# Kernel optimization log

Measured on AMD Instinct MI355X. Metric: run time of the kernel, lower is better.

The kernel has to match this reference:

```python
"""Hybrid decoder layer: parallel token mixers merged by per-channel sigmoid gates, then a squared-ReLU MLP.

Inputs:  x (BATCH, SEQ, D_MODEL) float32, mem (BATCH, 256, D_MODEL) float32,
         positions (BATCH, SEQ) int32 absolute token positions, plus per-layer parameters
         stacked on a leading DEPTH axis.
Output:  (BATCH, SEQ, D_MODEL) residual stream after DEPTH layers.

Per layer:
  h = RMSNorm(x)
  one combined projection h @ W_in -> columns for: dilated-attention q/k/v (3 head groups),
      DSA q/k/v, DSA indexer q/k/head-weights, memory-attention q, 3 branch gate logits
  branch A: LongNet-style causal dilated sliding-window attention, groups (128,1),(512,4),(2048,16),
            group outputs combined per head slot with weights = softmax denominators
  branch B: DSA sparse attention: indexer I[t,s] = sum_h w[t,h] relu(q_idx[t,h].k_idx[s]),
            top-k admissible causal keys gathered per query
  branch C: cross-attention (4 heads) into 256 memory tokens
  x = x + W_o( sum_b sigmoid(gate_b(h)) * (branch_b @ W_b) )
  x = x + W_2 relu(RMSNorm(x) @ W_1)^2
"""
import jax, jax.numpy as jnp
from jax import lax

D_MODEL = 1024
BATCH = 8
SEQ = 8192
DEPTH = 1

HEAD_DIM = 64
ROT_DIM = HEAD_DIM // 4
ROPE_THETA = 500000.0
DIL_GROUPS = ((128, 1), (512, 4), (2048, 16))
HEADS_PER_DIL_GROUP = 2
N_DIL_HEADS = HEADS_PER_DIL_GROUP * len(DIL_GROUPS)
DSA_Q_HEADS = 6
DSA_KV_HEADS = 2
DSA_TOPK_MAX = 256
IDX_HEADS = 8
IDX_DIM = 64
MEM_LEN = 256
MEM_HEADS = 4
N_BRANCHES = 3
D_FF = 4 * D_MODEL
Q_BLOCK = 128
EPS = 1e-6

DIL_W = N_DIL_HEADS * HEAD_DIM
DIL_OUT_W = HEADS_PER_DIL_GROUP * HEAD_DIM
DSA_Q_W = DSA_Q_HEADS * HEAD_DIM
DSA_KV_W = DSA_KV_HEADS * HEAD_DIM
IDX_Q_W = IDX_HEADS * IDX_DIM
MEM_Q_W = MEM_HEADS * HEAD_DIM
GATE_W = N_BRANCHES * D_MODEL
IN_SPLITS = (DIL_W, DIL_W, DIL_W, DSA_Q_W, DSA_KV_W, DSA_KV_W, IDX_Q_W, IDX_DIM, IDX_HEADS, MEM_Q_W, GATE_W)
IN_COLS = DIL_W * 3 + DSA_Q_W + DSA_KV_W * 2 + IDX_Q_W + IDX_DIM + IDX_HEADS + MEM_Q_W + GATE_W


def rms_norm(x, g):
    xf = x.astype(jnp.float32)
    y = xf * lax.rsqrt(jnp.mean(xf * xf, axis=-1, keepdims=True) + EPS)
    return (y * g.astype(jnp.float32)).astype(x.dtype)


def rotary(x, pos):
    half = ROT_DIM // 2
    inv = jnp.power(jnp.float32(ROPE_THETA), -jnp.arange(half, dtype=jnp.float32) / half)
    ang = pos.astype(jnp.float32)[..., None] * inv
    cos = jnp.cos(ang)[:, :, None, :]
    sin = jnp.sin(ang)[:, :, None, :]
    xr = x[..., :ROT_DIM].astype(jnp.float32)
    x1, x2 = xr[..., :half], xr[..., half:]
    rot = jnp.concatenate([x1 * cos - x2 * sin, x2 * cos + x1 * sin], axis=-1).astype(x.dtype)
    return jnp.concatenate([rot, x[..., ROT_DIM:]], axis=-1)


def split_heads(t, n, dh=HEAD_DIM):
    return t.reshape(t.shape[:-1] + (n, dh))


def dilated_window_attention(q, k, v, window, dilation):
    """Causal dilated window: query t attends keys t - j*dilation, j = 0..window/dilation.
    Keys are gathered by stride: residue class r = t mod dilation forms a subsequence on which the
    pattern is a plain causal band of width span = window/dilation, evaluated in banded blocks.
    q,k,v (B,S,H,dh) -> out (B,S,H,dh), lse (B,S,H) float32."""
    b, s, h, dh = q.shape
    span = window // dilation
    m = s // dilation
    nblk = -(-m // span)
    mp = nblk * span

    def to_sub(t):
        t = t.reshape(b, m, dilation, h, dh).transpose(0, 2, 1, 3, 4)
        return jnp.pad(t, ((0, 0), (0, 0), (0, mp - m), (0, 0), (0, 0)))

    def band(t):
        tp = jnp.pad(to_sub(t), ((0, 0), (0, 0), (span, 0), (0, 0), (0, 0)))
        tp = tp.reshape(b, dilation, nblk + 1, span, h, dh)
        return jnp.concatenate([tp[:, :, :-1], tp[:, :, 1:]], axis=3)

    qs = to_sub(q).reshape(b, dilation, nblk, span, h, dh)
    kb, vb = band(k), band(v)
    sc = jnp.einsum('brnqhd,brnkhd->brnhqk', qs, kb).astype(jnp.float32) * (dh ** -0.5)
    qi = jnp.arange(span)[:, None]
    kj = jnp.arange(2 * span)[None, :]
    dist = span + qi - kj
    in_band = (dist >= 0) & (dist <= span)
    blk = jnp.arange(nblk)[:, None, None]
    mask = in_band[None] & ((blk > 0) | (kj >= span)[None])
    sc = jnp.where(mask[None, None, :, None], sc, -jnp.inf)
    lse = jax.nn.logsumexp(sc, axis=-1)
    p = jnp.exp(sc - lse[..., None]).astype(v.dtype)
    o = jnp.einsum('brnhqk,brnkhd->brnqhd', p, vb)
    o = o.reshape(b, dilation, mp, h, dh)[:, :, :m].transpose(0, 2, 1, 3, 4).reshape(b, s, h, dh)
    lse = lse.transpose(0, 1, 2, 4, 3).reshape(b, dilation, mp, h)[:, :, :m]
    lse = lse.transpose(0, 2, 1, 3).reshape(b, s, h)
    return o, lse


def dsa_attention(q, k, v, qi, ki, wi):
    """q (B,S,HQ,dh), k/v (B,S,HKV,dh), qi (B,S,HI,dI), ki (B,S,dI), wi (B,S,HI) -> (B,S,HQ*dh)."""
    b, s, hq, dh = q.shape
    hkv = k.shape[2]
    grp = hq // hkv
    topk = min(DSA_TOPK_MAX, s // 4)
    nblk = s // Q_BLOCK
    key_pos = jnp.arange(s)
    gather = jax.vmap(lambda a, i: a[i])

    def blocks(t):
        return t.reshape((b, nblk, Q_BLOCK) + t.shape[2:]).swapaxes(0, 1)

    def one_block(args):
        n, qb, qib, wib = args
        t = n * Q_BLOCK + jnp.arange(Q_BLOCK)
        isc = jax.nn.relu(jnp.einsum('bqhd,bsd->bqhs', qib, ki))
        iscore = jnp.einsum('bqhs,bqh->bqs', isc, wib).astype(jnp.float32)
        causal = key_pos[None, :] <= t[:, None]
        iscore = jnp.where(causal[None], iscore, -jnp.inf)
        _, sel = lax.top_k(iscore, topk)
        valid = sel <= t[None, :, None]
        ks = gather(k, sel)
        vs = gather(v, sel)
        qg = qb.reshape(b, Q_BLOCK, hkv, grp, dh)
        sc = jnp.einsum('bqcgd,bqkcd->bqcgk', qg, ks).astype(jnp.float32) * (dh ** -0.5)
        sc = jnp.where(valid[:, :, None, None, :], sc, -jnp.inf)
        p = jax.nn.softmax(sc, axis=-1).astype(v.dtype)
        o = jnp.einsum('bqcgk,bqkcd->bqcgd', p, vs)
        return o.reshape(b, Q_BLOCK, hq * dh)

    out = lax.map(one_block, (jnp.arange(nblk), blocks(q), blocks(qi), blocks(wi)))
    return out.swapaxes(0, 1).reshape(b, s, hq * dh)


def memory_attention(qc, mem, g_mem, w_mem_kv, g_qc, g_kc):
    b, s = qc.shape[0], qc.shape[1]
    q = rms_norm(split_heads(qc, MEM_HEADS), g_qc)
    kv = (rms_norm(mem, g_mem) @ w_mem_kv).reshape(b, mem.shape[1], 2, MEM_HEADS, HEAD_DIM)
    km = rms_norm(kv[:, :, 0], g_kc)
    vm = kv[:, :, 1]
    sc = jnp.einsum('bshd,bmhd->bhsm', q, km).astype(jnp.float32) * (HEAD_DIM ** -0.5)
    p = jax.nn.softmax(sc, axis=-1).astype(vm.dtype)
    return jnp.einsum('bhsm,bmhd->bshd', p, vm).reshape(b, s, MEM_Q_W)


def hybrid_layer(x, mem, positions, g_mix, g_mem, w_in, g_qa, g_ka, g_qb, g_kb, g_qc, g_kc,
                 w_mem_kv, w_a, w_b, w_c, w_o, g_mlp, w_1, w_2):
    b, s, d = x.shape
    h = rms_norm(x, g_mix)
    proj = h @ w_in
    offs = []
    acc = 0
    for w in IN_SPLITS[:-1]:
        acc += w
        offs.append(acc)
    qa, ka, va, qb, kb, vb, qi, ki, wi, qc, gl = jnp.split(proj, offs, axis=-1)

    qa = rotary(rms_norm(split_heads(qa, N_DIL_HEADS), g_qa), positions)
    ka = rotary(rms_norm(split_heads(ka, N_DIL_HEADS), g_ka), positions)
    va = split_heads(va, N_DIL_HEADS)
    n_g = len(DIL_GROUPS)
    qa = qa.reshape(b, s, n_g, HEADS_PER_DIL_GROUP, HEAD_DIM)
    ka = ka.reshape(b, s, n_g, HEADS_PER_DIL_GROUP, HEAD_DIM)
    va = va.reshape(b, s, n_g, HEADS_PER_DIL_GROUP, HEAD_DIM)
    outs, lses = [], []
    for gi, (win, dil) in enumerate(DIL_GROUPS):
        o_g, l_g = dilated_window_attention(qa[:, :, gi], ka[:, :, gi], va[:, :, gi], win, dil)
        outs.append(o_g)
        lses.append(l_g)
    o_a = jnp.stack(outs, axis=2)
    alpha = jax.nn.softmax(jnp.stack(lses, axis=2), axis=2)
    y_a = (alpha[..., None].astype(o_a.dtype) * o_a).sum(axis=2).reshape(b, s, DIL_OUT_W) @ w_a

    qb = rotary(rms_norm(split_heads(qb, DSA_Q_HEADS), g_qb), positions)
    kb = rotary(rms_norm(split_heads(kb, DSA_KV_HEADS), g_kb), positions)
    vb = split_heads(vb, DSA_KV_HEADS)
    qi = rotary(split_heads(qi, IDX_HEADS, IDX_DIM), positions)
    ki = rotary(ki[:, :, None, :], positions)[:, :, 0]
    wi = wi * ((IDX_HEADS ** -0.5) * (IDX_DIM ** -0.5))
    y_b = dsa_attention(qb, kb, vb, qi, ki, wi) @ w_b

    y_c = memory_attention(qc, mem, g_mem, w_mem_kv, g_qc, g_kc) @ w_c

    gates = jax.nn.sigmoid(gl.astype(jnp.float32)).astype(x.dtype).reshape(b, s, N_BRANCHES, d)
    merged = gates[:, :, 0] * y_a + gates[:, :, 1] * y_b + gates[:, :, 2] * y_c
    x = x + merged @ w_o

    u = rms_norm(x, g_mlp) @ w_1
    return x + jnp.square(jax.nn.relu(u)) @ w_2


def setup_inputs(seed: int = 0) -> dict:
    key = jax.random.key(seed)
    ks = jax.random.split(key, 24)
    f32 = jnp.float32

    def nrm(k, shape, fan_in):
        return jax.random.normal(k, shape, f32) * (fan_in ** -0.5)

    def gain(k, shape):
        return 1.0 + 0.02 * jax.random.normal(k, shape, f32)

    x = jax.random.normal(ks[0], (BATCH, SEQ, D_MODEL), f32)
    mem = jax.random.normal(ks[1], (BATCH, MEM_LEN, D_MODEL), f32)
    offset = jax.random.randint(ks[2], (BATCH, 1), 0, 4096, dtype=jnp.int32)
    positions = offset + jnp.arange(SEQ, dtype=jnp.int32)[None, :]
    L = DEPTH
    return {
        "x": x,
        "mem": mem,
        "positions": positions,
        "g_mix": gain(ks[3], (L, D_MODEL)),
        "g_mem": gain(ks[4], (L, D_MODEL)),
        "w_in": nrm(ks[5], (L, D_MODEL, IN_COLS), D_MODEL),
        "g_qa": gain(ks[6], (L, HEAD_DIM)),
        "g_ka": gain(ks[7], (L, HEAD_DIM)),
        "g_qb": gain(ks[8], (L, HEAD_DIM)),
        "g_kb": gain(ks[9], (L, HEAD_DIM)),
        "g_qc": gain(ks[10], (L, HEAD_DIM)),
        "g_kc": gain(ks[11], (L, HEAD_DIM)),
        "w_mem_kv": nrm(ks[12], (L, D_MODEL, 2 * MEM_HEADS * HEAD_DIM), D_MODEL),
        "w_a": nrm(ks[13], (L, DIL_OUT_W, D_MODEL), DIL_OUT_W),
        "w_b": nrm(ks[14], (L, DSA_Q_W, D_MODEL), DSA_Q_W),
        "w_c": nrm(ks[15], (L, MEM_Q_W, D_MODEL), MEM_Q_W),
        "w_o": nrm(ks[16], (L, D_MODEL, D_MODEL), D_MODEL),
        "g_mlp": gain(ks[17], (L, D_MODEL)),
        "w_1": nrm(ks[18], (L, D_MODEL, D_FF), D_MODEL),
        "w_2": nrm(ks[19], (L, D_FF, D_MODEL), D_FF),
    }


def reference(x, mem, positions, g_mix, g_mem, w_in, g_qa, g_ka, g_qb, g_kb, g_qc, g_kc,
              w_mem_kv, w_a, w_b, w_c, w_o, g_mlp, w_1, w_2):
    for i in range(DEPTH):
        x = hybrid_layer(x, mem, positions, g_mix[i], g_mem[i], w_in[i], g_qa[i], g_ka[i],
                         g_qb[i], g_kb[i], g_qc[i], g_kc[i], w_mem_kv[i], w_a[i], w_b[i],
                         w_c[i], w_o[i], g_mlp[i], w_1[i], w_2[i])
    return x
```

## Files before the change

kernel.hip:

```cpp
#include <hip/hip_runtime.h>
#include <hip/hip_cooperative_groups.h>
#include <cstdio>
#include <cstdint>
namespace cg = cooperative_groups;
namespace pg8 {
#define PG8_LAS __attribute__((address_space(3)))
typedef unsigned short bf16_t;
typedef short bf16x8 __attribute__((ext_vector_type(8)));
typedef float f32x4 __attribute__((ext_vector_type(4)));
typedef unsigned u32x4 __attribute__((ext_vector_type(4)));
constexpr int BM = 256, BK = 64, HALF = 128, HTB = HALF * BK * 2  , STAGE_BYTES = 8 * HTB, NXCD = 8, WGM = 8;

__host__ __device__ __forceinline__ int lds_byte(int r, int c) { const int st = (r >> 4) * 2 + (c >> 5), rr = r & 15, cc = c & 31, ob = rr * 64 + cc * 2; return st * 1024 + (ob ^ (((ob >> 9) & 1) << 5)); }
__host__ __device__ __forceinline__ void stage_rc(int b, int& R, int& C) { const int st = b / 1024, sb = b % 1024, swz = sb ^ (((sb >> 9) & 1) << 5); R = (st >> 1) * 16 + swz / 64; C = (st & 1) * 32 + (swz % 64) / 2; }
__host__ __device__ __forceinline__ int perm32(int rho) { const int n = rho >> 4, i = rho & 15; return 8 * (i >> 2) + 4 * n + (i & 3); }

struct Unit { int pm, pn; };
struct Gemm { const bf16_t* A; const bf16_t* Bt; int M, N, K; };

struct StaticOrder {
    int nM, nN, nwg, G, c;
    __host__ __device__ void init(int M, int N, int G_, int c_) { nM = M / BM; nN = N / BM; nwg = nM * nN; G = G_; c = c_; }
    __host__ __device__ bool next(int i, Unit& u) const {
        const long L = (long)i * G + c; if (L >= nwg) return false;
        int wgid = (int)L; { const int q = nwg / NXCD, r = nwg % NXCD, xcd = wgid % NXCD, off = wgid / NXCD; wgid = (xcd < r ? xcd * (q + 1) : r * (q + 1) + (xcd - r) * q) + off; }
        const int nig = WGM * nN, gid = wgid / nig, fm = gid * WGM, gsz = (nM - fm) < WGM ? (nM - fm) : WGM;
        u.pm = fm + ((wgid % nig) % gsz); u.pn = (wgid % nig) / gsz; return true;
    }
    __device__ __forceinline__ void a_ready(const Unit&) const {}
    __device__ __forceinline__ void done(const Unit&) const {}
};

__device__ __forceinline__ unsigned cvt_pk_bf16(float lo, float hi) { unsigned r; asm volatile("v_cvt_pk_bf16_f32 %0, %1, %2" : "=v"(r) : "v"(lo), "v"(hi)); return r; }
typedef unsigned u32x2 __attribute__((ext_vector_type(2)));
__device__ __forceinline__ float bf_lo(unsigned w) { return __uint_as_float(w << 16); }
__device__ __forceinline__ float bf_hi(unsigned w) { return __uint_as_float(w & 0xffff0000u); }
__device__ __forceinline__ float sigmoidf_(float x) { return __builtin_amdgcn_rcpf(1.0f + __expf(-x)); }
struct EpiProj {
    static constexpr bool PERM = true, AFTER_DRAIN = false;
    bf16_t* Pq; bf16_t* G;
    __device__ __forceinline__ void operator()(const f32x4 (&acc)[2][2][4][2], const Unit& u, int wr, int wc, int fr, int fq) const {
        const bool gate = u.pn >= 11;
        bf16_t* base = gate ? G : Pq; const int ldc = gate ? 3072 : 2816;
        const int colt = (gate ? u.pn - 11 : u.pn) * BM;
        const int row0 = u.pm * BM + wr * 64 + fr, col0 = colt + wc * 32 + 8 * fq;
#pragma unroll
        for (int ai = 0; ai < 2; ++ai)
#pragma unroll
            for (int m = 0; m < 4; ++m) { bf16_t* rowp = base + (size_t)(row0 + ai * HALF + m * 16) * ldc + col0;
#pragma unroll
                for (int bj = 0; bj < 2; ++bj) { f32x4 v0 = acc[ai][bj][m][0], v1 = acc[ai][bj][m][1];
                    if (gate) { v0 = (f32x4){sigmoidf_(v0[0]), sigmoidf_(v0[1]), sigmoidf_(v0[2]), sigmoidf_(v0[3])}; v1 = (f32x4){sigmoidf_(v1[0]), sigmoidf_(v1[1]), sigmoidf_(v1[2]), sigmoidf_(v1[3])}; }
                    u32x4 w; w.x = cvt_pk_bf16(v0[0], v0[1]); w.y = cvt_pk_bf16(v0[2], v0[3]); w.z = cvt_pk_bf16(v1[0], v1[1]); w.w = cvt_pk_bf16(v1[2], v1[3]);
                    *(u32x4*)(rowp + bj * HALF) = w; } }
    }
};
template <int ACT> struct EpiBf16 {
    static constexpr bool PERM = true, AFTER_DRAIN = false;
    bf16_t* O; int ldc;
    __device__ __forceinline__ void operator()(const f32x4 (&acc)[2][2][4][2], const Unit& u, int wr, int wc, int fr, int fq) const {
        const int row0 = u.pm * BM + wr * 64 + fr, col0 = u.pn * BM + wc * 32 + 8 * fq;
#pragma unroll
        for (int ai = 0; ai < 2; ++ai)
#pragma unroll
            for (int m = 0; m < 4; ++m) { bf16_t* rowp = O + (size_t)(row0 + ai * HALF + m * 16) * ldc + col0;
#pragma unroll
                for (int bj = 0; bj < 2; ++bj) { f32x4 v0 = acc[ai][bj][m][0], v1 = acc[ai][bj][m][1];
                    if (ACT == 1) {
#pragma unroll
                        for (int e = 0; e < 4; ++e) { const float a = fmaxf(v0[e], 0.f), b = fmaxf(v1[e], 0.f); v0[e] = a * a; v1[e] = b * b; } }
                    u32x4 w; w.x = cvt_pk_bf16(v0[0], v0[1]); w.y = cvt_pk_bf16(v0[2], v0[3]); w.z = cvt_pk_bf16(v1[0], v1[1]); w.w = cvt_pk_bf16(v1[2], v1[3]);
                    *(u32x4*)(rowp + bj * HALF) = w; } }
    }
};
template <int MODE> struct EpiGate {
    static constexpr bool PERM = false, AFTER_DRAIN = false;
    const bf16_t* G; int gofs; bf16_t* merged;
    __device__ __forceinline__ void operator()(const f32x4 (&acc)[2][2][4][2], const Unit& u, int wr, int wc, int fr, int fq) const {
#pragma unroll
        for (int ai = 0; ai < 2; ++ai)
#pragma unroll
            for (int m = 0; m < 4; ++m) { const size_t r = (size_t)(u.pm * BM + ai * HALF + wr * 64 + m * 16 + fr);
#pragma unroll
                for (int bj = 0; bj < 2; ++bj)
#pragma unroll
                    for (int n = 0; n < 2; ++n) { const int c = u.pn * BM + bj * HALF + wc * 32 + n * 16 + 4 * fq;
                        const u32x2 gw = *(const u32x2*)(G + r * 3072 + gofs + c);
                        f32x4 v = acc[ai][bj][m][n]; v[0] *= bf_lo(gw.x); v[1] *= bf_hi(gw.x); v[2] *= bf_lo(gw.y); v[3] *= bf_hi(gw.y);
                        u32x2* mp = (u32x2*)(merged + r * 1024 + c);
                        if (MODE >= 1) { const u32x2 pw = *mp; v[0] += bf_lo(pw.x); v[1] += bf_hi(pw.x); v[2] += bf_lo(pw.y); v[3] += bf_hi(pw.y); }
                        u32x2 w; w.x = cvt_pk_bf16(v[0], v[1]); w.y = cvt_pk_bf16(v[2], v[3]); *mp = w; } }
    }
};
struct EpiRes {
    static constexpr bool PERM = false, AFTER_DRAIN = false;
    const float* base; float* out;
    __device__ __forceinline__ void operator()(const f32x4 (&acc)[2][2][4][2], const Unit& u, int wr, int wc, int fr, int fq) const {
#pragma unroll
        for (int ai = 0; ai < 2; ++ai)
#pragma unroll
            for (int m = 0; m < 4; ++m) { const size_t r = (size_t)(u.pm * BM + ai * HALF + wr * 64 + m * 16 + fr);
#pragma unroll
                for (int bj = 0; bj < 2; ++bj)
#pragma unroll
                    for (int n = 0; n < 2; ++n) { const int c = u.pn * BM + bj * HALF + wc * 32 + n * 16 + 4 * fq;
                        const f32x4 bs = *(const f32x4*)(base + r * 1024 + c); *(f32x4*)(out + r * 1024 + c) = bs + acc[ai][bj][m][n]; } }
    }
};
template <class Epi, class Sched, bool ALIGN_EPI = false, bool SP2 = false>
__device__ __forceinline__ void gemm_phase(PG8_LAS unsigned char* lds, const Gemm g, const Sched& S, const Epi& E) {
    int tid_l = threadIdx.x; asm volatile("" : "+v"(tid_l));
    const int tid = tid_l, wid = __builtin_amdgcn_readfirstlane(tid >> 6), lane = tid & 63, wr = wid >> 2, wc = wid & 3, fr = lane & 15, fq = lane >> 4;
    const int K = g.K, nt = K / BK;
    unsigned voffA[2], voffB[2];
#pragma unroll
    for (int i = 0; i < 2; ++i) { int R, C; stage_rc(tid * 16 + i * 8192, R, C); const int Rb = Epi::PERM ? ((R & ~31) + perm32(R & 31)) : R;
        voffA[i] = (unsigned)(R * K + C) * 2u; voffB[i] = (unsigned)(Rb * K + C) * 2u; }
    const size_t kstep = (size_t)(BK * 2);
    const size_t hstep = (size_t)HALF * K * 2;
    const size_t tstep = 2 * hstep;
    const unsigned ldsw = (unsigned)wid * 1024u;
    const int aoff = lds_byte(wr * 64 + fr, fq * 8), boff = lds_byte(wc * 32 + fr, fq * 8);
#define PG8_SA(b, h) (((b) * 2 + (h)) * HTB)
#define PG8_SB(b, h) ((4 + (b) * 2 + (h)) * HTB)
#define PG8_STAGE(bufoff, gbase, voff) do { _Pragma("unroll") for (int _i = 0; _i < 2; ++_i) \
        __builtin_amdgcn_global_load_lds((const unsigned*)((const char*)(gbase) + (voff)[_i]), (PG8_LAS unsigned*)(lds + (bufoff) + ldsw + _i * 8192), 16, 0, 0); } while (0)
#define PG8_LDA(dst, b, h) do { _Pragma("unroll") for (int m = 0; m < 4; ++m) _Pragma("unroll") for (int k = 0; k < 2; ++k) dst[m][k] = *(const PG8_LAS bf16x8*)(lds + PG8_SA(b, h) + aoff + m * 2048 + k * 1024); } while (0)
#define PG8_LDB(dst, b, h) do { _Pragma("unroll") for (int n = 0; n < 2; ++n) _Pragma("unroll") for (int k = 0; k < 2; ++k) dst[n][k] = *(const PG8_LAS bf16x8*)(lds + PG8_SB(b, h) + boff + n * 2048 + k * 1024); } while (0)
#define PG8_MMA(ai, bj, At, Bt) do { __builtin_amdgcn_s_setprio(1); _Pragma("unroll") for (int m = 0; m < 4; ++m) _Pragma("unroll") for (int n = 0; n < 2; ++n) _Pragma("unroll") for (int k = 0; k < 2; ++k) \
        acc[ai][bj][m][n] = __builtin_amdgcn_mfma_f32_16x16x32_bf16(Bt[n][k], At[m][k], acc[ai][bj][m][n], 0, 0, 0); __builtin_amdgcn_s_setprio(0); } while (0)
#define PG8_WAIT_V(n) asm volatile("s_waitcnt vmcnt(" #n ")" ::: "memory")
#define PG8_WAIT_L(n) asm volatile("s_waitcnt lgkmcnt(" #n ")" ::: "memory")
#define PG8_BAR __builtin_amdgcn_s_barrier()
#define PG8_SCHED __builtin_amdgcn_sched_barrier(0)
    Unit cur, nxt; int ui = 0;
    if (!S.next(0, cur)) return;
    f32x4 acc[2][2][4][2];
#pragma unroll
    for (int a = 0; a < 2; ++a)
#pragma unroll
        for (int b = 0; b < 2; ++b)
#pragma unroll
            for (int m = 0; m < 4; ++m)
#pragma unroll
                for (int n = 0; n < 2; ++n) acc[a][b][m][n] = (f32x4){0.f, 0.f, 0.f, 0.f};
    bf16x8 At[4][2], B0[2][2], B1[2][2];
    const char* cA = (const char*)g.A + (size_t)cur.pm * tstep; const char* cB = (const char*)g.Bt + (size_t)cur.pn * tstep;
    S.a_ready(cur);
    if constexpr (SP2) {
        PG8_STAGE(PG8_SB(0, 0), cB, voffB); PG8_STAGE(PG8_SB(0, 1), cB + hstep, voffB); PG8_STAGE(PG8_SA(0, 0), cA, voffA); PG8_STAGE(PG8_SA(0, 1), cA + hstep, voffA);
        if (wr == 1) PG8_BAR;
        PG8_WAIT_V(2); PG8_BAR;
        PG8_STAGE(PG8_SB(1, 0), cB + kstep, voffB); PG8_STAGE(PG8_SA(1, 0), cA + kstep, voffA); PG8_STAGE(PG8_SB(1, 1), cB + hstep + kstep, voffB);
        PG8_WAIT_V(6); PG8_BAR;
    } else {
        PG8_STAGE(PG8_SB(0, 0), cB, voffB); PG8_STAGE(PG8_SA(0, 0), cA, voffA); PG8_STAGE(PG8_SB(0, 1), cB + hstep, voffB); PG8_STAGE(PG8_SA(0, 1), cA + hstep, voffA);
        if (wr == 1) PG8_BAR;
        PG8_WAIT_V(4); PG8_BAR;
        PG8_STAGE(PG8_SB(1, 0), cB + kstep, voffB); PG8_STAGE(PG8_SA(1, 0), cA + kstep, voffA); PG8_STAGE(PG8_SB(1, 1), cB + hstep + kstep, voffB);
        PG8_WAIT_V(6); PG8_BAR;
    }
    for (;;) {
        const bool has_next = S.next(ui + 1, nxt);
        const char* nA = has_next ? (const char*)g.A + (size_t)nxt.pm * tstep : cA; const char* nB = has_next ? (const char*)g.Bt + (size_t)nxt.pn * tstep : cB;
        for (int t = 0; t < nt; t += 2) {
            const bool last = (t == nt - 2);
            const char* a1 = cA + (size_t)(t + 1) * kstep;
            const char* a2 = last ? nA : cA + (size_t)(t + 2) * kstep; const char* b2 = last ? nB : cB + (size_t)(t + 2) * kstep;
            const char* a3 = a2 + kstep; const char* b3 = b2 + kstep;
            if (last && has_next) S.a_ready(nxt);
            if constexpr (SP2) {
            PG8_LDB(B0, 0, 0); PG8_LDB(B1, 0, 1); PG8_SCHED; PG8_LDA(At, 0, 0); PG8_STAGE(PG8_SA(1, 1), a1 + hstep, voffA);
            PG8_WAIT_V(8); PG8_WAIT_L(0); PG8_BAR; PG8_MMA(0, 0, At, B0); PG8_MMA(0, 1, At, B1); PG8_BAR; PG8_SCHED;
            PG8_LDA(At, 0, 1); PG8_STAGE(PG8_SB(0, 0), b2, voffB); PG8_STAGE(PG8_SB(0, 1), b2 + hstep, voffB); PG8_STAGE(PG8_SA(0, 0), a2, voffA);
// ... 306 lines not shown
    LAS unsigned char* kwr = wl + r8 * KROWE + ch8 * 16; LAS unsigned char* vwr = wl + 4608 + r8 * VROWE + ch8 * 16;
    const LAS unsigned char* krd = wl + qi * KROWE + hi * 16;
    const LAS unsigned char* vrd = wl + 4608 + (4 * hi + ((lane & 15) >> 2)) * VROWE + (((lane >> 4) & 1) * 16 + 4 * (lane & 3)) * 2;
    const size_t tokrow = (size_t)b * SEQ + qb * 32 + qi;
    bf16x8 qf[4];
#pragma unroll
    for (int ks = 0; ks < 4; ++ks) qf[ks] = *(const bf16x8*)(Pq + tokrow * NQ + C_QC + head * 64 + 16 * ks + 8 * hi);
    f32x16 o0, o1;
#pragma unroll
    for (int i = 0; i < 16; ++i) { o0[i] = 0.f; o1[i] = 0.f; }
    float l = 0.f;
    const bf16* Mb = MKV + (size_t)b * MEML * 512;
    u32x4 kgA[4], kgB[4], vgA[4], vgB[4];
#define MM_LOAD(kg_, vg_, kb_) do { _Pragma("unroll") for (int i = 0; i < 4; ++i) { const bf16* row_ = Mb + (size_t)(32 * (kb_) + 8 * i + r8) * 512 + head * 64 + ch8 * 8; \
        kg_[i] = *(const u32x4*)(row_); vg_[i] = *(const u32x4*)(row_ + 256); } } while (0)
#define MM_COMP(kg_, vg_) do { \
        _Pragma("unroll") for (int i = 0; i < 4; ++i) { *(LAS u32x4*)(kwr + 8 * i * KROWE) = kg_[i]; *(LAS u32x4*)(vwr + 8 * i * VROWE) = vg_[i]; } \
        LDS_ORDER(); \
        f32x16 s_; \
        _Pragma("unroll") for (int i = 0; i < 16; ++i) s_[i] = 0.f; \
        _Pragma("unroll") for (int ks = 0; ks < 4; ++ks) { const bf16x8 kf_ = *(const LAS bf16x8*)(krd + ks * 32); s_ = MFMA32(kf_, qf[ks], s_); } \
        float p_[16]; \
        _Pragma("unroll") for (int i = 0; i < 16; ++i) { p_[i] = __expf(s_[i] * 0.125f); l += p_[i]; } \
        _Pragma("unroll") for (int st = 0; st < 2; ++st) { \
            const bf16x8 pb = pack8(p_[8 * st + 0], p_[8 * st + 1], p_[8 * st + 2], p_[8 * st + 3], p_[8 * st + 4], p_[8 * st + 5], p_[8 * st + 6], p_[8 * st + 7]); \
            const s16x4e l0_ = lds_tr16e(vrd + st * 16 * VROWE), h0_ = lds_tr16e(vrd + (st * 16 + 8) * VROWE), l1_ = lds_tr16e(vrd + st * 16 * VROWE + 64), h1_ = lds_tr16e(vrd + (st * 16 + 8) * VROWE + 64); \
            o0 = MFMA32(((bf16x8){l0_[0], l0_[1], l0_[2], l0_[3], h0_[0], h0_[1], h0_[2], h0_[3]}), pb, o0); \
            o1 = MFMA32(((bf16x8){l1_[0], l1_[1], l1_[2], l1_[3], h1_[0], h1_[1], h1_[2], h1_[3]}), pb, o1); } \
        LDS_ORDER(); } while (0)
    MM_LOAD(kgA, vgA, 0);
#pragma unroll 1
    for (int kb = 0; kb < 8; kb += 2) {
        MM_LOAD(kgB, vgB, kb + 1);
        MM_COMP(kgA, vgA);
        MM_LOAD(kgA, vgA, (kb + 2 < 7 ? kb + 2 : 7));
        MM_COMP(kgB, vgB);
    }
#undef MM_LOAD
#undef MM_COMP
    l += __shfl_xor(l, 32);
    const float inv = 1.0f / l;
    bf16* orow = OC + tokrow * 256 + head * 64;
#pragma unroll
    for (int g4 = 0; g4 < 4; ++g4) {
        u32x2 w0, w1; w0.x = pk2(o0[4 * g4] * inv, o0[4 * g4 + 1] * inv); w0.y = pk2(o0[4 * g4 + 2] * inv, o0[4 * g4 + 3] * inv);
        w1.x = pk2(o1[4 * g4] * inv, o1[4 * g4 + 1] * inv); w1.y = pk2(o1[4 * g4 + 2] * inv, o1[4 * g4 + 3] * inv);
        *(u32x2*)(orow + 8 * g4 + 4 * hi) = w0; *(u32x2*)(orow + 32 + 8 * g4 + 4 * hi) = w1;
    }
}

__device__ __forceinline__ int hist_find9(const LAS unsigned* h, int K, int lane, int& above_out) {
    const u32x4 ha = *(const LAS u32x4*)(h + 8 * lane), hb = *(const LAS u32x4*)(h + 8 * lane + 4);
    const int cnt[8] = {(int)ha.x, (int)ha.y, (int)ha.z, (int)ha.w, (int)hb.x, (int)hb.y, (int)hb.z, (int)hb.w};
    int tot = 0;
#pragma unroll
    for (int i = 0; i < 8; ++i) tot += cnt[i];
    int suf = tot;
#pragma unroll
    for (int off = 1; off < 64; off <<= 1) { const int t = __shfl_down(suf, off); if (lane + off < 64) suf += t; }
    const int above = suf - tot;
    const bool pred = (above < K) && (suf >= K);
    int bin = 8 * lane, abv = above, c = above; bool found = false;
#pragma unroll
    for (int i = 7; i >= 0; --i) { if (!found) { if (c + cnt[i] >= K) { bin = 8 * lane + i; abv = c; found = true; } else c += cnt[i]; } }
    const unsigned long long bal = __ballot(pred);
    const int src = bal ? (int)__ffsll((long long)bal) - 1 : 0;
    above_out = __shfl(abv, src);
    return __shfl(bin, src);
}

typedef _Float16 h16x8 __attribute__((ext_vector_type(8)));
constexpr int SB_SC = 0, SB_HIST = 131072, SB_CANDV = 147456, SB_CANDI = 151552, SB_MM = 155648;
constexpr int CCAP = 256;
__device__ __forceinline__ void dsa_select_phase(LAS unsigned char* lds, const bf16* Pq, const bf16* KIF, unsigned short* LISTS, unsigned short* CNT, int G, int bid, int wave, int lane_in) {
    LAS _Float16* sc = (LAS _Float16*)(lds + SB_SC);
    LAS unsigned* hist = (LAS unsigned*)(lds + SB_HIST);
    LAS _Float16* candv = (LAS _Float16*)(lds + SB_CANDV);
    LAS unsigned short* candi = (LAS unsigned short*)(lds + SB_CANDI);
    LAS float* mm = (LAS float*)(lds + SB_MM);
    const int q = wave;
    LAS _Float16* myS = sc + q * 8192;
    LAS unsigned* myHist = hist + q * 512;
    LAS _Float16* myCv = candv + q * CCAP; LAS unsigned short* myCi = candi + q * CCAP;
    bf16x8 nqA[4], nqB[4], nk0[2][4]; u32x4 nwr[4];
#define UNIT_PREFETCH(u_) do { const int b_ = (u_) & 7, t0_ = ((u_) >> 3) * 8; const size_t rowb_ = (size_t)b_ * SEQ; \
        const int m_ = lane_in & 31, hi_ = lane_in >> 5, qq_ = ((m_ >> 2) & 1) * 2 + (m_ >> 4), hh_ = ((m_ >> 3) & 1) * 4 + (m_ & 3); \
        _Pragma("unroll") for (int ks = 0; ks < 4; ++ks) { nqA[ks] = *(const bf16x8*)(Pq + (rowb_ + t0_ + qq_) * NQ + C_QI + hh_ * 64 + 16 * ks + 8 * hi_); nqB[ks] = *(const bf16x8*)(Pq + (rowb_ + t0_ + 4 + qq_) * NQ + C_QI + hh_ * 64 + 16 * ks + 8 * hi_); } \
        _Pragma("unroll") for (int j = 0; j < 4; ++j) nwr[j] = *(const u32x4*)(Pq + (rowb_ + t0_ + (j >> 1) * 4 + 2 * hi_ + (j & 1)) * NQ + C_WI); \
        const int lastp_ = ((t0_ + 8 + 63) >> 6) - 1; const int p0_ = wave < lastp_ ? wave : lastp_; const bf16* kb_ = KIF + (size_t)b_ * (SEQ * 64) + lane_in * 8; \
        _Pragma("unroll") for (int h2 = 0; h2 < 2; ++h2) _Pragma("unroll") for (int ks = 0; ks < 4; ++ks) nk0[h2][ks] = *(const bf16x8*)(kb_ + (size_t)((2 * p0_ + h2) * 4 + ks) * 512); } while (0)
    UNIT_PREFETCH(bid);
#pragma unroll 1
    for (int u = bid; u < MTOK / 8; u += G) {
        const int b = u & 7, t0 = (u >> 3) * 8;
        const size_t rowb = (size_t)b * SEQ;
        {
            int lane = lane_in; asm volatile("" : "+v"(lane));
            const int m = lane & 31, hi = lane >> 5;
            const int qq = ((m >> 2) & 1) * 2 + (m >> 4), hh = ((m >> 3) & 1) * 4 + (m & 3);
            bf16x8 qfA[4], qfB[4];
#pragma unroll
            for (int ks = 0; ks < 4; ++ks) { qfA[ks] = nqA[ks]; qfB[ks] = nqB[ks]; }
            const float WS = 0.04419417382415922f;
            f32x2 wv[4][4];
#pragma unroll
            for (int j = 0; j < 4; ++j) { const u32x4 wr_ = nwr[j];
                wv[j][0] = (f32x2){wlo(wr_.x) * WS, whi(wr_.x) * WS}; wv[j][1] = (f32x2){wlo(wr_.y) * WS, whi(wr_.y) * WS}; wv[j][2] = (f32x2){wlo(wr_.z) * WS, whi(wr_.z) * WS}; wv[j][3] = (f32x2){wlo(wr_.w) * WS, whi(wr_.w) * WS}; }
            const int npp = (t0 + 8 + 63) >> 6;
            const bf16* kbase = KIF + (size_t)b * (SEQ * 64) + lane * 8;
            bf16x8 k0[2][4], k1[2][4];
#define SC_LOAD(buf, pp_) do { _Pragma("unroll") for (int h2 = 0; h2 < 2; ++h2) _Pragma("unroll") for (int ks = 0; ks < 4; ++ks) \
                buf[h2][ks] = *(const bf16x8*)(kbase + (size_t)((2 * (pp_) + h2) * 4 + ks) * 512); } while (0)
#define SC_TILE(qf_, j0_, qofs_, buf_, h2_) do { f32x16 acc; \
                _Pragma("unroll") for (int i = 0; i < 16; ++i) acc[i] = 0.f; \
                _Pragma("unroll") for (int ks = 0; ks < 4; ++ks) acc = MFMA32(qf_[ks], buf_[h2_][ks], acc); \
                f32x2 a0 = {0.f, 0.f}, a1 = {0.f, 0.f}; \
                _Pragma("unroll") for (int i = 0; i < 4; ++i) { \
                    const f32x2 r0 = {__builtin_amdgcn_fmed3f(acc[2 * i], 0.f, INFINITY), __builtin_amdgcn_fmed3f(acc[2 * i + 1], 0.f, INFINITY)}; \
                    const f32x2 r1 = {__builtin_amdgcn_fmed3f(acc[8 + 2 * i], 0.f, INFINITY), __builtin_amdgcn_fmed3f(acc[9 + 2 * i], 0.f, INFINITY)}; \
                    a0 = wv[j0_][i] * r0 + a0; a1 = wv[j0_ + 1][i] * r1 + a1; } \
                const _Float16 h0 = (_Float16)(a0.x + a0.y), h1 = (_Float16)(a1.x + a1.y);     \
                sc[(qofs_ + 2 * hi) * 8192 + key] = h0; sc[(qofs_ + 2 * hi + 1) * 8192 + key] = h1; } while (0)
#define SC_COMP(buf, pp_) do { _Pragma("unroll") for (int h2 = 0; h2 < 2; ++h2) { const int key = 64 * (pp_) + 32 * h2 + m; SC_TILE(qfA, 0, 0, buf, h2); SC_TILE(qfB, 2, 4, buf, h2); } } while (0)
            const int lastp = npp - 1;
#pragma unroll
            for (int h2 = 0; h2 < 2; ++h2)
#pragma unroll
                for (int ks = 0; ks < 4; ++ks) k0[h2][ks] = nk0[h2][ks];
#pragma unroll 1
            for (int pp = wave; pp < npp; pp += 16) {
                SC_LOAD(k1, (pp + 8 < lastp ? pp + 8 : lastp));
                SC_COMP(k0, pp);
                SC_LOAD(k0, (pp + 16 < lastp ? pp + 16 : lastp));
                if (pp + 8 < npp) SC_COMP(k1, pp + 8);
            }
#undef SC_LOAD
#undef SC_TILE
#undef SC_COMP
            *(LAS u32x4*)(myHist + 8 * lane) = (u32x4){0u, 0u, 0u, 0u}; *(LAS u32x4*)(myHist + 8 * lane + 4) = (u32x4){0u, 0u, 0u, 0u};
        }
        __syncthreads();
        { const int un = u + G < MTOK / 8 ? u + G : u; UNIT_PREFETCH(un); }
        const int tq = t0 + q, nk = tq + 1;
        {
            int lane = lane_in; asm volatile("" : "+v"(lane));
            const unsigned long long lt_mask = (1ull << lane) - 1ull;
            unsigned short* drow = LISTS + (size_t)(rowb + tq) * 256;
            int nsel = 0;
            if (t0 + 8 <= 256) {
#pragma unroll 1
                for (int c = 0; c * 64 < nk; ++c) { const int e = c * 64 + lane; if (e < nk) drow[e] = (unsigned short)e; }
                nsel = nk;
            } else {
                float lo, hv;
                {
                    h16x8 vmn, vmx;
#pragma unroll
                    for (int i = 0; i < 8; ++i) { vmn[i] = (_Float16)INFINITY; vmx[i] = (_Float16)(-INFINITY); }
                    int cb = 0;
#pragma unroll 1
                    for (; cb + 512 <= nk; cb += 512) { const h16x8 v = *(const LAS h16x8*)(myS + cb + 8 * lane); vmn = __builtin_elementwise_min(vmn, v); vmx = __builtin_elementwise_max(vmx, v); }
                    if (cb < nk) { const h16x8 v = *(const LAS h16x8*)(myS + cb + 8 * lane);
#pragma unroll
                        for (int i = 0; i < 8; ++i) if (cb + 8 * lane + i < nk) { vmn[i] = vmn[i] < v[i] ? vmn[i] : v[i]; vmx[i] = vmx[i] > v[i] ? vmx[i] : v[i]; } }
                    float a = (float)vmn[0], bmx = (float)vmx[0];
#pragma unroll
                    for (int i = 1; i < 8; ++i) { a = fminf(a, (float)vmn[i]); bmx = fmaxf(bmx, (float)vmx[i]); }
                    lo = wave_min(a); hv = wave_max(bmx);
                }
                const float scale = (hv > lo) ? 511.0f / (hv - lo) : 0.f;
                {
                    int cb = 0;
#pragma unroll 1
                    for (; cb + 512 <= nk; cb += 512) {
                        const h16x8 v = *(const LAS h16x8*)(myS + cb + 8 * lane);
#pragma unroll
                        for (int i = 0; i < 8; ++i) { const unsigned k = (unsigned)fminf(((float)v[i] - lo) * scale, 511.0f); atomicAdd((unsigned*)&myHist[k], 1u); }
                    }
                    if (cb < nk) {
                        const h16x8 v = *(const LAS h16x8*)(myS + cb + 8 * lane);
#pragma unroll
                        for (int i = 0; i < 8; ++i) if (cb + 8 * lane + i < nk) { const unsigned k = (unsigned)fminf(((float)v[i] - lo) * scale, 511.0f); atomicAdd((unsigned*)&myHist[k], 1u); }
                    }
                }
                LDS_WAIT();
                int abv1; const int T = hist_find9(myHist, 256, lane, abv1);
                const int rem2 = 256 - abv1;
                const float Tf = (float)T, Tp1 = (float)(T + 1);
                int ncand = 0;
#pragma unroll 1
                for (int cb = 0; cb < nk; cb += 512) {
                    const h16x8 v = *(const LAS h16x8*)(myS + cb + 8 * lane);
                    const bool full = cb + 512 <= nk;
#pragma unroll
                    for (int i = 0; i < 8; ++i) {
                        const int e = cb + 8 * lane + i; const float vf = (float)v[i]; const float x = (vf - lo) * scale; const bool ok = full || e < nk;
                        const bool sel = ok && x >= Tp1, cnd = ok && x >= Tf && !(x >= Tp1);
                        const unsigned long long ms = __ballot(sel), mc = __ballot(cnd);
                        if (sel) { const int pos = nsel + __popcll(ms & lt_mask); if (pos < 256) drow[pos] = (unsigned short)e; }
                        nsel += __popcll(ms);
                        if (mc) {
                            if (cnd) { const int pos = ncand + __popcll(mc & lt_mask); if (pos < CCAP) { myCv[pos] = v[i]; myCi[pos] = (unsigned short)e; } }
                            ncand += __popcll(mc);
                        }
                    }
                }
                if (ncand > CCAP) ncand = CCAP;
                LDS_WAIT();
#pragma unroll 1
                for (int c0 = 0; c0 < ncand; c0 += 64) {
                    const int ci = c0 + lane; const bool have = ci < ncand;
                    const float vi = have ? (float)myCv[ci] : 0.f; const int ii = have ? (int)myCi[ci] : 0;
                    int rank = 0;
#pragma unroll 1
                    for (int j = 0; j < ncand; ++j) { const float vj = (float)myCv[j]; const int ij = (int)myCi[j]; rank += (vj > vi || (vj == vi && ij < ii)) ? 1 : 0; }
                    const bool sel = have && rank < rem2;
                    const unsigned long long ms = __ballot(sel);
                    if (sel) { const int pos = nsel + __popcll(ms & lt_mask); if (pos < 256) drow[pos] = (unsigned short)ii; }
                    nsel += __popcll(ms);
                }
                if (nsel > 256) nsel = 256;
            }
            if (lane == 0) CNT[rowb + tq] = (unsigned short)nsel;
        }
        __syncthreads();
    }
}
#undef UNIT_PREFETCH

typedef short s16x4 __attribute__((ext_vector_type(4)));
__device__ __forceinline__ s16x4 lds_tr16(const LAS unsigned char* p) { return __builtin_bit_cast(s16x4, __builtin_amdgcn_ds_read_tr16_b64_v4i16((LAS s16x4*)p)); }
constexpr int KROW = 144;
constexpr int VROW = 192;
__device__ __forceinline__ void dsa_attn_phase(LAS unsigned char* lds, const bf16* Pq, const unsigned short* LISTS, const unsigned short* CNT, bf16* OB, int bid, int wave, int lane_in) {
    LAS unsigned char* Vst = lds + wave * 16384;
    LAS unsigned short* Pst = (LAS unsigned short*)(lds + wave * 16384 + 6144);
    LAS unsigned short* myList = (LAS unsigned short*)(lds + wave * 16384 + 6400);
    LAS unsigned char* qst = lds + wave * 16384 + 6912;
    LAS unsigned char* Kst = lds + wave * 16384 + 7424;
    const int b = bid & 7, widx = (bid >> 3) * 8 + wave;
    const size_t rowb = (size_t)b * SEQ;
#pragma unroll 1
    for (int tq = widx; tq < SEQ; tq += 256) {
        int nsel = (int)CNT[rowb + tq]; nsel = nsel < 1 ? 1 : (nsel > 256 ? 256 : nsel); nsel = __builtin_amdgcn_readfirstlane(nsel);
#pragma unroll 1
    for (int c = 0; c < 2; ++c) {
        int lane = lane_in; asm volatile("" : "+v"(lane));
        {
            if (c == 0) {
            const u32x2 lw = *(const u32x2*)(LISTS + (rowb + tq) * 256 + 4 * lane);
            unsigned e0 = lw.x & 0xffffu, e1 = lw.x >> 16, e2 = lw.y & 0xffffu, e3 = lw.y >> 16;
            e0 = e0 > (unsigned)tq ? (unsigned)tq : e0; e1 = e1 > (unsigned)tq ? (unsigned)tq : e1; e2 = e2 > (unsigned)tq ? (unsigned)tq : e2; e3 = e3 > (unsigned)tq ? (unsigned)tq : e3;
            *(LAS u32x2*)(myList + 4 * lane) = (u32x2){e0 | (e1 << 16), e2 | (e3 << 16)};
            }
            if (lane < 32) {
                const int h = lane >> 3, chn = lane & 7;
                const u32x4 qv = lane < 24 ? *(const u32x4*)(Pq + (rowb + tq) * NQ + C_QB + (3 * c + h) * 64 + chn * 8) : (u32x4){0u, 0u, 0u, 0u};
                const int qoff = lane < 24 ? (chn * 64 + h * 16) : ((lane - 24) * 64 + 48);
                *(LAS u32x4*)(qst + qoff) = qv;
            }
        }
        LDS_WAIT();
        const int m = lane & 31, hi = lane >> 5;
        const int r8 = lane >> 3, ch8 = lane & 7;
        f32x16 O0, O1;
#pragma unroll
        for (int i = 0; i < 16; ++i) { O0[i] = 0.f; O1[i] = 0.f; }
        float lp[3] = {0.f, 0.f, 0.f};
        const int nbk = (nsel + 31) >> 5;
        const bf16* kbase = Pq + rowb * NQ + C_KB + c * 64 + ch8 * 8;
        const bf16* vbase = Pq + rowb * NQ + C_VB + c * 64 + ch8 * 8;
        const LAS unsigned char* qrd = qst + hi * 64 + (m < 3 ? m : 3) * 16;
        const LAS unsigned char* prd = (const LAS unsigned char*)Pst + (m < 3 ? m : 2) * 64 + 8 * hi;
        const LAS unsigned char* vrd = Vst + (4 * hi + ((lane & 15) >> 2)) * VROW + (((lane >> 4) & 1) * 16 + 4 * (lane & 3)) * 2;
        LAS unsigned char* vwr = Vst + r8 * VROW + ch8 * 16;
        LAS unsigned char* kwr = Kst + r8 * KROW + ch8 * 16;
        const LAS unsigned char* krd = Kst + m * KROW + hi * 16;
        u32x4 kA[4], kB[4], kC[4]; u32x4 vA[4], vB[4], vC[4];
#define KV_LOAD(kbuf, vbuf, bk_) do { _Pragma("unroll") for (int i = 0; i < 4; ++i) { const int jj_ = 32 * (bk_) + 8 * i + r8; const int key_ = (int)myList[jj_ < 256 ? jj_ : 255]; \
            kbuf[i] = *(const u32x4*)(kbase + (size_t)key_ * NQ); vbuf[i] = *(const u32x4*)(vbase + (size_t)key_ * NQ); } } while (0)
#define BLOCK(kbuf, vbuf, bk_) do { \
            _Pragma("unroll") for (int i = 0; i < 4; ++i) { *(LAS u32x4*)(vwr + 8 * i * VROW) = vbuf[i]; *(LAS u32x4*)(kwr + 8 * i * KROW) = kbuf[i]; } \
            LDS_ORDER(); \
            { f32x16 sacc; \
                _Pragma("unroll") for (int i = 0; i < 16; ++i) sacc[i] = 0.f; \
                _Pragma("unroll") for (int ks = 0; ks < 4; ++ks) { const bf16x8 qa = *(const LAS bf16x8*)(qrd + ks * 128); const bf16x8 kf = *(const LAS bf16x8*)(krd + ks * 32); sacc = MFMA32(qa, kf, sacc); } \
                const bool pv_ = (lane < 32) && (32 * (bk_) + m < nsel); \
                _Pragma("unroll") for (int g = 0; g < 3; ++g) { const float p = pv_ ? __expf(sacc[g] * 0.125f) : 0.f; lp[g] += p; if (lane < 32) Pst[g * 32 + m] = (unsigned short)f2bf(p); } } \
            LDS_ORDER(); \
            _Pragma("unroll") for (int s2 = 0; s2 < 2; ++s2) { \
                const u32x2 pl = *(const LAS u32x2*)(prd + s2 * 32), ph = *(const LAS u32x2*)(prd + s2 * 32 + 16); \
                const bf16x8 pb = __builtin_bit_cast(bf16x8, (u32x4){pl.x, pl.y, ph.x, ph.y}); \
                _Pragma("unroll") for (int db = 0; db < 2; ++db) { \
                    const s16x4 vl = lds_tr16(vrd + s2 * 16 * VROW + db * 64), vh = lds_tr16(vrd + (s2 * 16 + 8) * VROW + db * 64); \
                    const bf16x8 va = (bf16x8){vl[0], vl[1], vl[2], vl[3], vh[0], vh[1], vh[2], vh[3]}; \
                    if (db == 0) O0 = MFMA32(va, pb, O0); else O1 = MFMA32(va, pb, O1); } } \
            LDS_ORDER(); } while (0)
        KV_LOAD(kA, vA, 0);
        KV_LOAD(kB, vB, 1);
#pragma unroll 1
        for (int bk = 0; bk < nbk; bk += 3) {
            KV_LOAD(kC, vC, bk + 2);
            BLOCK(kA, vA, bk);
            KV_LOAD(kA, vA, bk + 3);
            if (bk + 1 < nbk) BLOCK(kB, vB, bk + 1);
            KV_LOAD(kB, vB, bk + 4);
            if (bk + 2 < nbk) BLOCK(kC, vC, bk + 2);
        }
#undef KV_LOAD
#undef BLOCK
#pragma unroll
// ... 193 lines not shown
```

Measured before the change: 4.529 ms.

## Widen gate epilogue to 16-byte accesses and drop cross-unit prefetch in DSA select

```diff
diff --git a/kernel.hip b/kernel.hip
--- a/kernel.hip
+++ b/kernel.hip
@@ -74,22 +74,23 @@
     }
 };
 template <int MODE> struct EpiGate {
-    static constexpr bool PERM = false, AFTER_DRAIN = false;
+    static constexpr bool PERM = true, AFTER_DRAIN = false;
     const bf16_t* G; int gofs; bf16_t* merged;
     __device__ __forceinline__ void operator()(const f32x4 (&acc)[2][2][4][2], const Unit& u, int wr, int wc, int fr, int fq) const {
+        const int row0 = u.pm * BM + wr * 64 + fr, col0 = u.pn * BM + wc * 32 + 8 * fq;
 #pragma unroll
         for (int ai = 0; ai < 2; ++ai)
 #pragma unroll
-            for (int m = 0; m < 4; ++m) { const size_t r = (size_t)(u.pm * BM + ai * HALF + wr * 64 + m * 16 + fr);
-#pragma unroll
-                for (int bj = 0; bj < 2; ++bj)
-#pragma unroll
-                    for (int n = 0; n < 2; ++n) { const int c = u.pn * BM + bj * HALF + wc * 32 + n * 16 + 4 * fq;
-                        const u32x2 gw = *(const u32x2*)(G + r * 3072 + gofs + c);
-                        f32x4 v = acc[ai][bj][m][n]; v[0] *= bf_lo(gw.x); v[1] *= bf_hi(gw.x); v[2] *= bf_lo(gw.y); v[3] *= bf_hi(gw.y);
-                        u32x2* mp = (u32x2*)(merged + r * 1024 + c);
-                        if (MODE >= 1) { const u32x2 pw = *mp; v[0] += bf_lo(pw.x); v[1] += bf_hi(pw.x); v[2] += bf_lo(pw.y); v[3] += bf_hi(pw.y); }
-                        u32x2 w; w.x = cvt_pk_bf16(v[0], v[1]); w.y = cvt_pk_bf16(v[2], v[3]); *mp = w; } }
+            for (int m = 0; m < 4; ++m) { const size_t r = (size_t)(row0 + ai * HALF + m * 16);
+#pragma unroll
+                for (int bj = 0; bj < 2; ++bj) { const int c = col0 + bj * HALF;
+                    const u32x4 gw = *(const u32x4*)(G + r * 3072 + gofs + c);
+                    f32x4 v0 = acc[ai][bj][m][0], v1 = acc[ai][bj][m][1];
+                    v0[0] *= bf_lo(gw.x); v0[1] *= bf_hi(gw.x); v0[2] *= bf_lo(gw.y); v0[3] *= bf_hi(gw.y); v1[0] *= bf_lo(gw.z); v1[1] *= bf_hi(gw.z); v1[2] *= bf_lo(gw.w); v1[3] *= bf_hi(gw.w);
+                    u32x4* mp = (u32x4*)(merged + r * 1024 + c);
+                    if (MODE >= 1) { const u32x4 pw = *mp; v0[0] += bf_lo(pw.x); v0[1] += bf_hi(pw.x); v0[2] += bf_lo(pw.y); v0[3] += bf_hi(pw.y); v1[0] += bf_lo(pw.z); v1[1] += bf_hi(pw.z); v1[2] += bf_lo(pw.w); v1[3] += bf_hi(pw.w); }
+                    u32x4 w; w.x = cvt_pk_bf16(v0[0], v0[1]); w.y = cvt_pk_bf16(v0[2], v0[3]); w.z = cvt_pk_bf16(v1[0], v1[1]); w.w = cvt_pk_bf16(v1[2], v1[3]);
+                    *mp = w; } }
     }
 };
 struct EpiRes {
@@ -562,14 +563,6 @@
     LAS _Float16* myS = sc + q * 8192;
     LAS unsigned* myHist = hist + q * 512;
     LAS _Float16* myCv = candv + q * CCAP; LAS unsigned short* myCi = candi + q * CCAP;
-    bf16x8 nqA[4], nqB[4], nk0[2][4]; u32x4 nwr[4];
-#define UNIT_PREFETCH(u_) do { const int b_ = (u_) & 7, t0_ = ((u_) >> 3) * 8; const size_t rowb_ = (size_t)b_ * SEQ; \
-        const int m_ = lane_in & 31, hi_ = lane_in >> 5, qq_ = ((m_ >> 2) & 1) * 2 + (m_ >> 4), hh_ = ((m_ >> 3) & 1) * 4 + (m_ & 3); \
-        _Pragma("unroll") for (int ks = 0; ks < 4; ++ks) { nqA[ks] = *(const bf16x8*)(Pq + (rowb_ + t0_ + qq_) * NQ + C_QI + hh_ * 64 + 16 * ks + 8 * hi_); nqB[ks] = *(const bf16x8*)(Pq + (rowb_ + t0_ + 4 + qq_) * NQ + C_QI + hh_ * 64 + 16 * ks + 8 * hi_); } \
-        _Pragma("unroll") for (int j = 0; j < 4; ++j) nwr[j] = *(const u32x4*)(Pq + (rowb_ + t0_ + (j >> 1) * 4 + 2 * hi_ + (j & 1)) * NQ + C_WI); \
-        const int lastp_ = ((t0_ + 8 + 63) >> 6) - 1; const int p0_ = wave < lastp_ ? wave : lastp_; const bf16* kb_ = KIF + (size_t)b_ * (SEQ * 64) + lane_in * 8; \
-        _Pragma("unroll") for (int h2 = 0; h2 < 2; ++h2) _Pragma("unroll") for (int ks = 0; ks < 4; ++ks) nk0[h2][ks] = *(const bf16x8*)(kb_ + (size_t)((2 * p0_ + h2) * 4 + ks) * 512); } while (0)
-    UNIT_PREFETCH(bid);
 #pragma unroll 1
     for (int u = bid; u < MTOK / 8; u += G) {
         const int b = u & 7, t0 = (u >> 3) * 8;
@@ -580,11 +573,11 @@
             const int qq = ((m >> 2) & 1) * 2 + (m >> 4), hh = ((m >> 3) & 1) * 4 + (m & 3);
             bf16x8 qfA[4], qfB[4];
 #pragma unroll
-            for (int ks = 0; ks < 4; ++ks) { qfA[ks] = nqA[ks]; qfB[ks] = nqB[ks]; }
+            for (int ks = 0; ks < 4; ++ks) { qfA[ks] = *(const bf16x8*)(Pq + (rowb + t0 + qq) * NQ + C_QI + hh * 64 + 16 * ks + 8 * hi); qfB[ks] = *(const bf16x8*)(Pq + (rowb + t0 + 4 + qq) * NQ + C_QI + hh * 64 + 16 * ks + 8 * hi); }
             const float WS = 0.04419417382415922f;
             f32x2 wv[4][4];
 #pragma unroll
-            for (int j = 0; j < 4; ++j) { const u32x4 wr_ = nwr[j];
+            for (int j = 0; j < 4; ++j) { const u32x4 wr_ = *(const u32x4*)(Pq + (rowb + t0 + (j >> 1) * 4 + 2 * hi + (j & 1)) * NQ + C_WI);
                 wv[j][0] = (f32x2){wlo(wr_.x) * WS, whi(wr_.x) * WS}; wv[j][1] = (f32x2){wlo(wr_.y) * WS, whi(wr_.y) * WS}; wv[j][2] = (f32x2){wlo(wr_.z) * WS, whi(wr_.z) * WS}; wv[j][3] = (f32x2){wlo(wr_.w) * WS, whi(wr_.w) * WS}; }
             const int npp = (t0 + 8 + 63) >> 6;
             const bf16* kbase = KIF + (size_t)b * (SEQ * 64) + lane * 8;
@@ -603,10 +596,7 @@
                 sc[(qofs_ + 2 * hi) * 8192 + key] = h0; sc[(qofs_ + 2 * hi + 1) * 8192 + key] = h1; } while (0)
 #define SC_COMP(buf, pp_) do { _Pragma("unroll") for (int h2 = 0; h2 < 2; ++h2) { const int key = 64 * (pp_) + 32 * h2 + m; SC_TILE(qfA, 0, 0, buf, h2); SC_TILE(qfB, 2, 4, buf, h2); } } while (0)
             const int lastp = npp - 1;
-#pragma unroll
-            for (int h2 = 0; h2 < 2; ++h2)
-#pragma unroll
-                for (int ks = 0; ks < 4; ++ks) k0[h2][ks] = nk0[h2][ks];
+            SC_LOAD(k0, (wave < lastp ? wave : lastp));
 #pragma unroll 1
             for (int pp = wave; pp < npp; pp += 16) {
                 SC_LOAD(k1, (pp + 8 < lastp ? pp + 8 : lastp));
@@ -620,7 +610,6 @@
             *(LAS u32x4*)(myHist + 8 * lane) = (u32x4){0u, 0u, 0u, 0u}; *(LAS u32x4*)(myHist + 8 * lane + 4) = (u32x4){0u, 0u, 0u, 0u};
         }
         __syncthreads();
-        { const int un = u + G < MTOK / 8 ? u + G : u; UNIT_PREFETCH(un); }
         const int tq = t0 + q, nk = tq + 1;
         {
             int lane = lane_in; asm volatile("" : "+v"(lane));
@@ -706,7 +695,6 @@
         __syncthreads();
     }
 }
-#undef UNIT_PREFETCH
 
 typedef short s16x4 __attribute__((ext_vector_type(4)));
 __device__ __forceinline__ s16x4 lds_tr16(const LAS unsigned char* p) { return __builtin_bit_cast(s16x4, __builtin_amdgcn_ds_read_tr16_b64_v4i16((LAS s16x4*)p)); }
```

New measurement: 4.460 ms. No clear change (-1.5%).
